# Optimization experiments

Hardware: AMD Instinct MI355X
Metric: run time of the kernel (lower is better)

The kernel has to match this reference:

```python
"""Two-layer hybrid decoder trunk with parallel head groups (Hymba-style).

Each layer: half-step SwiGLU FFN -> parallel token mixing (differential attention
head group + HGRN2 gated linear recurrence head group, one combined input projection,
outputs concatenated into one output projection) -> half-step SwiGLU FFN.
Pre-RMSNorm before every sub-layer, plain residual adds, final RMSNorm.

Inputs:  x (BATCH, SEQ, D_MODEL) float32 plus stacked per-layer parameters.
Output:  (BATCH, SEQ, D_MODEL).
"""
import math
import jax, jax.numpy as jnp
from jax import lax

D_MODEL = 2048
BATCH = 2
SEQ = 8192
DEPTH = 2

ATTN_WIDTH = D_MODEL // 2
HGRN_WIDTH = D_MODEL - ATTN_WIDTH
ATTN_HEADS = 8
ATTN_HEAD_DIM = ATTN_WIDTH // (2 * ATTN_HEADS)
ATTN_V_DIM = 2 * ATTN_HEAD_DIM
HGRN_EXPAND = 128
HGRN_HEADS = HGRN_WIDTH // HGRN_EXPAND
HGRN_KEY_DIM = HGRN_EXPAND
HGRN_VAL_DIM = HGRN_WIDTH // HGRN_HEADS
D_FF = int(math.ceil(8 * D_MODEL / 3 / 256)) * 256
IN_WIDTH = 3 * ATTN_WIDTH + 4 * HGRN_WIDTH
SPLITS = (ATTN_WIDTH, 2 * ATTN_WIDTH, 3 * ATTN_WIDTH,
          3 * ATTN_WIDTH + HGRN_WIDTH, 3 * ATTN_WIDTH + 2 * HGRN_WIDTH,
          3 * ATTN_WIDTH + 3 * HGRN_WIDTH)
Q_BLOCK = 128
CHUNK = 64
NORM_EPS = 1e-6
SUBLN_EPS = 1e-5


def rmsnorm(x, w, eps=NORM_EPS):
    x32 = x.astype(jnp.float32)
    y = x32 * lax.rsqrt(jnp.mean(x32 * x32, axis=-1, keepdims=True) + eps)
    return (y * w.astype(jnp.float32)).astype(x.dtype)


def swiglu(h, w_gate, w_up, w_down):
    return (jax.nn.silu(h @ w_gate) * (h @ w_up)) @ w_down


def diff_attention(q, k, v, lam):
    '''Causal differential attention, NoPE.
    q, k: (B, S, H, 2, d); v: (B, S, H, 2d); lam: scalar. Returns (B, S, H, 2d).'''
    B, S, H, _, d = q.shape
    nb = S // Q_BLOCK
    q_blocks = jnp.moveaxis((q * (d ** -0.5)).reshape(B, nb, Q_BLOCK, H, 2, d), 1, 0)
    key_pos = jnp.arange(S)

    def one_block(args):
        blk, qb = args
        q_pos = blk * Q_BLOCK + jnp.arange(Q_BLOCK)
        s = jnp.einsum('bqhcd,bkhcd->bhcqk', qb, k, preferred_element_type=jnp.float32)
        causal = key_pos[None, :] <= q_pos[:, None]
        p = jax.nn.softmax(jnp.where(causal, s, -jnp.inf), axis=-1)
        p_diff = p[:, :, 0] - lam * p[:, :, 1]
        return jnp.einsum('bhqk,bkhv->bqhv', p_diff.astype(v.dtype), v)

    o = lax.map(one_block, (jnp.arange(nb), q_blocks))
    return jnp.moveaxis(o, 0, 1).reshape(B, S, H, v.shape[-1])


def hgrn2_chunked(q, z_f, i, lb):
    '''HGRN2 recurrence S_t = diag(f_t) S_{t-1} + (1 - f_t)^T i_t, o_t = q_t S_t,
    f_t = lb + (1 - lb) sigmoid(z_t), evaluated chunkwise.
    q, z_f: (B, S, H, dk); i: (B, S, H, dv); lb: (H, dk). Returns (B, S, H, dv) f32.'''
    f32 = jnp.float32
    q = q.astype(f32)
    z = z_f.astype(f32)
    v = i.astype(f32)
    lb = lb.astype(f32)
    log_f = jnp.logaddexp(jnp.log(lb), jnp.log1p(-lb) + jax.nn.log_sigmoid(z))
    k = (1.0 - lb) * jax.nn.sigmoid(-z)
    B, S, H, dk = q.shape
    dv = v.shape[-1]
    n = S // CHUNK

    def to_chunks(t):
        return t.reshape(B, n, CHUNK, H, t.shape[-1]).transpose(1, 0, 3, 2, 4)

    mask = jnp.tril(jnp.ones((CHUNK, CHUNK), dtype=bool))

    def step(state, inp):
        qc, gc, kc, vc = inp
        b = jnp.cumsum(gc, axis=2)
        o_inter = jnp.einsum('bhtk,bhkv->bhtv', qc * jnp.exp(b), state)
        rel = b[:, :, :, None, :] - b[:, :, None, :, :]
        decay = jnp.exp(jnp.where(mask[:, :, None], rel, -jnp.inf))
        scores = jnp.einsum('bhtk,bhtsk,bhsk->bhts', qc, decay, kc)
        o_intra = jnp.einsum('bhts,bhsv->bhtv', scores, vc)
        b_last = b[:, :, -1:, :]
        state = (jnp.exp(b_last[:, :, 0, :])[..., None] * state
                 + jnp.einsum('bhsk,bhsv->bhkv', kc * jnp.exp(b_last - b), vc))
        return state, o_inter + o_intra

    state0 = jnp.zeros((B, H, dk, dv), f32)
    _, o = lax.scan(step, state0, (to_chunks(q), to_chunks(log_f), to_chunks(k), to_chunks(v)))
    return o.transpose(1, 0, 3, 2, 4).reshape(B, S, H, dv)


def hybrid_mixer(h, w_in, lq1, lk1, lq2, lk2, subln_w, lb, gnorm_w, w_out, layer_idx):
    '''Parallel head groups: differential attention || HGRN2, one in/out projection.'''
    B, S, _ = h.shape
    proj = h @ w_in
    q_a, k_a, v_a, q_h, f_h, i_h, g_h = jnp.split(proj, SPLITS, axis=-1)

    lambda_init = 0.8 - 0.6 * math.exp(-0.3 * layer_idx)
    lam = (jnp.exp(jnp.sum(lq1.astype(jnp.float32) * lk1.astype(jnp.float32)))
           - jnp.exp(jnp.sum(lq2.astype(jnp.float32) * lk2.astype(jnp.float32)))
           + lambda_init)
    attn = diff_attention(q_a.reshape(B, S, ATTN_HEADS, 2, ATTN_HEAD_DIM),
                          k_a.reshape(B, S, ATTN_HEADS, 2, ATTN_HEAD_DIM),
                          v_a.reshape(B, S, ATTN_HEADS, ATTN_V_DIM), lam)
    attn = (rmsnorm(attn, subln_w, SUBLN_EPS) * (1.0 - lambda_init)).reshape(B, S, ATTN_WIDTH)

    rec = hgrn2_chunked(q_h.reshape(B, S, HGRN_HEADS, HGRN_KEY_DIM),
                        f_h.reshape(B, S, HGRN_HEADS, HGRN_KEY_DIM),
                        i_h.reshape(B, S, HGRN_HEADS, HGRN_VAL_DIM),
                        lb.reshape(HGRN_HEADS, HGRN_KEY_DIM))
    rec = rmsnorm(rec.reshape(B, S, HGRN_WIDTH).astype(h.dtype), gnorm_w) * jax.nn.silu(g_h)

    return jnp.concatenate([attn.astype(h.dtype), rec], axis=-1) @ w_out


def setup_inputs(seed: int = 0) -> dict:
    key = jax.random.key(seed)
    ks = jax.random.split(key, 20)
    f32 = jnp.float32

    def nrm(k, shape, scale):
        return jax.random.normal(k, shape, f32) * scale

    def gain(k, shape):
        return 1.0 + 0.02 * jax.random.normal(k, shape, f32)

    L, D, F = DEPTH, D_MODEL, D_FF
    return {
        'x': nrm(ks[0], (BATCH, SEQ, D), 1.0),
        'ffn1_norm': gain(ks[1], (L, D)),
        'ffn1_w_gate': nrm(ks[2], (L, D, F), D ** -0.5),
        'ffn1_w_up': nrm(ks[3], (L, D, F), D ** -0.5),
        'ffn1_w_down': nrm(ks[4], (L, F, D), F ** -0.5),
        'mix_norm': gain(ks[5], (L, D)),
        'w_in': nrm(ks[6], (L, D, IN_WIDTH), D ** -0.5),
        'lambda_q1': nrm(ks[7], (L, ATTN_HEAD_DIM), 0.1),
        'lambda_k1': nrm(ks[8], (L, ATTN_HEAD_DIM), 0.1),
        'lambda_q2': nrm(ks[9], (L, ATTN_HEAD_DIM), 0.1),
        'lambda_k2': nrm(ks[10], (L, ATTN_HEAD_DIM), 0.1),
        'attn_subln': gain(ks[11], (L, ATTN_V_DIM)),
        'hgrn_lower_bounds': nrm(ks[12], (L, HGRN_HEADS * HGRN_KEY_DIM), 0.5),
        'hgrn_out_norm': gain(ks[13], (L, HGRN_WIDTH)),
        'w_out': nrm(ks[14], (L, D, D), D ** -0.5),
        'ffn2_norm': gain(ks[15], (L, D)),
        'ffn2_w_gate': nrm(ks[16], (L, D, F), D ** -0.5),
        'ffn2_w_up': nrm(ks[17], (L, D, F), D ** -0.5),
        'ffn2_w_down': nrm(ks[18], (L, F, D), F ** -0.5),
        'final_norm': gain(ks[19], (D,)),
    }


def reference(x, ffn1_norm, ffn1_w_gate, ffn1_w_up, ffn1_w_down, mix_norm, w_in,
              lambda_q1, lambda_k1, lambda_q2, lambda_k2, attn_subln, hgrn_lower_bounds,
              hgrn_out_norm, w_out, ffn2_norm, ffn2_w_gate, ffn2_w_up, ffn2_w_down,
              final_norm):
    lb_all = jnp.cumsum(jax.nn.softmax(hgrn_lower_bounds.astype(jnp.float32), axis=0), axis=0)
    lb_all = jnp.clip(lb_all - lb_all[0:1], 0.0, 1.0)
    for l in range(DEPTH):
        x = x + 0.5 * swiglu(rmsnorm(x, ffn1_norm[l]), ffn1_w_gate[l], ffn1_w_up[l], ffn1_w_down[l])
        x = x + hybrid_mixer(rmsnorm(x, mix_norm[l]), w_in[l], lambda_q1[l], lambda_k1[l],
                             lambda_q2[l], lambda_k2[l], attn_subln[l], lb_all[l],
                             hgrn_out_norm[l], w_out[l], l)
        x = x + 0.5 * swiglu(rmsnorm(x, ffn2_norm[l]), ffn2_w_gate[l], ffn2_w_up[l], ffn2_w_down[l])
    return rmsnorm(x, final_norm)
```

## Files before the change

### kernel.hip

```cpp
#include <hip/hip_runtime.h>
#include <hip/hip_bf16.h>
#include <hip/hip_cooperative_groups.h>
#include <cstdio>
#include <cstdint>
#include <cmath>
namespace cg = cooperative_groups;
namespace pg8 {
#define PG8_LAS __attribute__((address_space(3)))
typedef unsigned short bf16_t;
typedef short bf16x8 __attribute__((ext_vector_type(8)));
typedef float f32x4 __attribute__((ext_vector_type(4)));
typedef unsigned u32x4 __attribute__((ext_vector_type(4)));
constexpr int BM = 256, BK = 64, HALF = 128, HTB = HALF * BK * 2  , STAGE_BYTES = 8 * HTB, NXCD = 8, WGM = 8;

__host__ __device__ __forceinline__ int lds_byte(int r, int c) { const int st = (r >> 4) * 2 + (c >> 5), rr = r & 15, cc = c & 31, ob = rr * 64 + cc * 2; return st * 1024 + (ob ^ (((ob >> 9) & 1) << 5)); }
__host__ __device__ __forceinline__ void stage_rc(int b, int& R, int& C) { const int st = b / 1024, sb = b % 1024, swz = sb ^ (((sb >> 9) & 1) << 5); R = (st >> 1) * 16 + swz / 64; C = (st & 1) * 32 + (swz % 64) / 2; }
__host__ __device__ __forceinline__ int perm32(int rho) { const int n = rho >> 4, i = rho & 15; return 8 * (i >> 2) + 4 * n + (i & 3); }

struct Unit { int pm, pn; };
__host__ __device__ __forceinline__ size_t toff(int m, int k, int nt) { return ((size_t)((m >> 8) * nt + (k >> 6)) * 256 + (m & 255)) * 64 + (k & 63); }
struct Gemm { const bf16_t* A; const bf16_t* Bt; int M, N, K; };

struct StaticOrder {
    int nM, nN, nwg, G, c;
// ... 120 lines not shown
                for (int bj = 0; bj < 2; ++bj) { const u32x4 b = bs[m][bj];
                    const f32x4 b0 = {__builtin_bit_cast(float, b.x << 16), __builtin_bit_cast(float, b.x & 0xffff0000u), __builtin_bit_cast(float, b.y << 16), __builtin_bit_cast(float, b.y & 0xffff0000u)};
                    const f32x4 b1 = {__builtin_bit_cast(float, b.z << 16), __builtin_bit_cast(float, b.z & 0xffff0000u), __builtin_bit_cast(float, b.w << 16), __builtin_bit_cast(float, b.w & 0xffff0000u)};
                    const f32x4 o0 = b0 + acc[ai][bj][m][0] * alpha, o1 = b1 + acc[ai][bj][m][1] * alpha;
                    ss += (o0[0] * o0[0] + o0[1] * o0[1]) + (o0[2] * o0[2] + o0[3] * o0[3]) + (o1[0] * o1[0] + o1[1] * o1[1]) + (o1[2] * o1[2] + o1[3] * o1[3]);
                    u32x4 w; w.x = cvt_pk_bf16(o0[0], o0[1]); w.y = cvt_pk_bf16(o0[2], o0[3]); w.z = cvt_pk_bf16(o1[0], o1[1]); w.w = cvt_pk_bf16(o1[2], o1[3]);
                    *(u32x4*)(xb + toff(row, col0 + bj * HALF, ldc >> 6)) = w; }
                ss += shx(ss, fr + 16 * fq, 16); ss += shx(ss, fr + 16 * fq, 32);
                if (fq == 0) ssq[(size_t)row * 32 + u.pn * 4 + wc] = ss; }
            asm volatile("" ::: "memory");
        }
    }
};

template <class Epi, class Sched, bool ALIGN_EPI = false, bool SP2 = false>
__device__ __forceinline__ void gemm_phase(PG8_LAS unsigned char* lds, const Gemm g, const Sched& S, const Epi& E) {
    int tid_o = threadIdx.x; asm volatile("" : "+v"(tid_o));
    const int tid = tid_o, wid = __builtin_amdgcn_readfirstlane(tid >> 6), lane = tid & 63, wr = wid >> 2, wc = wid & 3, fr = lane & 15, fq = lane >> 4;
    const int K = g.K, nt = K / BK;
    unsigned voffA[2], voffB[2];
#pragma unroll
    for (int i = 0; i < 2; ++i) { int R, C; stage_rc(tid * 16 + i * 8192, R, C); const int Rb = Epi::PERM ? ((R & ~31) + perm32(R & 31)) : R;
        voffA[i] = (unsigned)(R * BK + C) * 2u; voffB[i] = (unsigned)(Rb * BK + C) * 2u; }
    const size_t kstep = (size_t)(BK * 2), kstepB = (size_t)BM * BK * 2;
    const size_t hstep = (size_t)HALF * K * 2, hstepB = (size_t)HALF * BK * 2;
    const size_t tstep = 2 * hstep;
    const unsigned ldsw = (unsigned)wid * 1024u;
    const int aoff = lds_byte(wr * 64 + fr, fq * 8), boff = lds_byte(wc * 32 + fr, fq * 8);
#define PG8_SA(b, h) (((b) * 2 + (h)) * HTB)
#define PG8_SB(b, h) ((4 + (b) * 2 + (h)) * HTB)
#define PG8_STAGE(bufoff, gbase, voff) do { _Pragma("unroll") for (int _i = 0; _i < 2; ++_i) \
        __builtin_amdgcn_global_load_lds((const unsigned*)((const char*)(gbase) + (voff)[_i]), (PG8_LAS unsigned*)(lds + (bufoff) + ldsw + _i * 8192), 16, 0, 0); } while (0)
// ... 165 lines not shown
      asm volatile("ds_read_b64_tr_b16 %0,%1 offset:%c2":"=&v"(lo[ks]):"v"(vb),"i"(d0*4096+ks*1024):"memory");
      asm volatile("ds_read_b64_tr_b16 %0,%1 offset:%c2":"=&v"(hi[ks]):"v"(vb),"i"(d0*4096+ks*1024+512):"memory");}
    asm volatile("s_waitcnt lgkmcnt(0)":::"memory");SBAR();
    #define PK(k) (bf16x8){lo[k][0],lo[k][1],lo[k][2],lo[k][3],hi[k][0],hi[k][1],hi[k][2],hi[k][3]}
    o[d0]=__builtin_amdgcn_mfma_f32_32x32x16_bf16(pa0,PK(0),o[d0],0,0,0);
    o[d0]=__builtin_amdgcn_mfma_f32_32x32x16_bf16(pa1,PK(1),o[d0],0,0,0);
    o[d0]=__builtin_amdgcn_mfma_f32_32x32x16_bf16(pa2,PK(2),o[d0],0,0,0);
    o[d0]=__builtin_amdgcn_mfma_f32_32x32x16_bf16(pa3,PK(3),o[d0],0,0,0);
    #undef PK
  }
}

#ifndef ATTN_STORE16
#define ATTN_STORE16(p,v) (*(u32x4*)(p)=(v))
#endif
template<int THRL> __device__ __forceinline__ void attn_unit(int b,int qcol,int kcol,int vcol,int ocol,int qb,const bf16*__restrict__ P,bf16*__restrict__ O,char*shm){
  int tid_o=threadIdx.x; asm volatile("":"+v"(tid_o)); const int tid=tid_o,lane=tid&63,r32=lane&31,hi=lane>>5; const int wid=__builtin_amdgcn_readfirstlane(tid>>6);
  const long rowbase=(long)b*SEQ; const int q0=qb*QB;
  const bf16*Qw=P+(rowbase+q0+wid*QBLK)*PIN+qcol;
  const bf16*Kh=P+rowbase*PIN+kcol,*Vh=P+rowbase*PIN+vcol;
  const unsigned lds0=(unsigned)(uintptr_t)shm;
  float*wsf=(float*)(shm+LDS_WS)+wid*64;
  const bf16*ksrc=Kh+(long)lane*PIN+wid*8;
  const bf16*vsrc=Vh+(long)(16*(wid&3)+(lane>>2))*PIN+(wid>>2)*32+(lane&3)*8;
  const unsigned kdst=lds0+LDS_K+wid*1024, vdst=lds0+LDS_V+wid*1024;
  #define DMA_K(t,slot) glds16(ksrc+(long)(t)*KVBLK*PIN,(unsigned)__builtin_amdgcn_readfirstlane(kdst+(slot)))
  #define DMA_V(t,slot) do{ glds16(vsrc+(long)(t)*KVBLK*PIN,(unsigned)__builtin_amdgcn_readfirstlane(vdst+2*(slot))); glds16(vsrc+(long)(t)*KVBLK*PIN+64,(unsigned)__builtin_amdgcn_readfirstlane(vdst+2*(slot)+SLOTB)); }while(0)
  const int vb0=(int)(lds0+LDS_V)+((lane>>4)&1)*32+(lane&3)*8+(4*hi+((lane&15)>>2))*64;
  const char*Kbase=shm+LDS_K; bf16x8 kf[8];
  const lds_cptr shm3=(lds_cptr)shm; const lds_cptr kp0=shm3+LDS_K+hi*1024+r32*16; const lds_cptr vp0=shm3+LDS_V+((lane>>4)&1)*32+(lane&3)*8+(4*hi+((lane&15)>>2))*64;
  const int NT=(q0+QB)/KVBLK;
  DMA_K(0,0);DMA_V(0,0);DMA_K(1,SLOTB);
// ... 187 lines not shown
#define XB_TOPGEN   3392
#define XCD_BAR_WORDS 3456
#define XB_SPIN_CAP (1u << 18)

__device__ __forceinline__ unsigned xb_ld(unsigned* p)              { return __hip_atomic_load(p, __ATOMIC_RELAXED, __HIP_MEMORY_SCOPE_AGENT); }
__device__ __forceinline__ unsigned xb_add(unsigned* p, unsigned v) { return __hip_atomic_fetch_add(p, v, __ATOMIC_RELAXED, __HIP_MEMORY_SCOPE_AGENT); }
__device__ __forceinline__ unsigned xb_xcc_id() { return (unsigned)__builtin_amdgcn_s_getreg((3 << 11) | 20) & 0xFu; }
#define XB_SPIN(cond, bar) do { unsigned _sp = 0; while (cond) { __builtin_amdgcn_s_sleep(1); \
    if ((++_sp & 255u) == 0u) { if (xb_ld(&(bar)[XB_TMO])) break; if (_sp > XB_SPIN_CAP) { atomicAdd(&(bar)[XB_TMO], 1u); break; } } } } while (0)

struct XcdBarrier {
    unsigned* bar; unsigned x;
    volatile LAS unsigned* st;
};

__device__ __forceinline__ XcdBarrier xcd_barrier_post(unsigned* bar, volatile LAS unsigned* st) {
    XcdBarrier b; b.bar = bar; b.x = xb_xcc_id(); b.st = st;
    if (threadIdx.x == 0) (void)xb_add(&bar[XB_XCNT(b.x)], 1u);
    return b;
}
__device__ __forceinline__ void xcd_barrier_complete(unsigned* bar, unsigned x, unsigned& nloc, unsigned& nx) {
    const unsigned G = gridDim.x * gridDim.y * gridDim.z;
    unsigned sum, cnt, mine, sp = 0u;
    for (;;) {
        sum = 0u; cnt = 0u; mine = 0u;
#pragma unroll
        for (unsigned j = 0; j < 16; ++j) { const unsigned c = xb_ld(&bar[XB_XCNT(j)]); sum += c; cnt += (c > 0u) ? 1u : 0u; mine = (j == x) ? c : mine; }
        if (sum == G) break;
        __builtin_amdgcn_s_sleep(1);
        if ((++sp & 255u) == 0u) { if (xb_ld(&bar[XB_TMO])) break; if (sp > XB_SPIN_CAP) { atomicAdd(&bar[XB_TMO], 1u); break; } }
    }
    nloc = mine > 0u ? mine : 1u; nx = cnt > 0u ? cnt : 1u;
}

__device__ __forceinline__ void xcd_barrier(const XcdBarrier& b) {
    asm volatile("s_waitcnt vmcnt(0)" ::: "memory");
    __syncthreads();
    if (threadIdx.x == 0) {
        unsigned* bar = b.bar;
        __builtin_amdgcn_s_waitcnt(0);
        unsigned nloc = b.st[0], nx = b.st[1];
        if (nloc == 0u) { xcd_barrier_complete(bar, b.x, nloc, nx); b.st[0] = nloc; b.st[1] = nx; }
        const unsigned old = xb_add(&bar[XB_XSUB(b.x)], 1u);
        const unsigned gen = old / nloc;
        if (old + 1u == (gen + 1u) * nloc) {
            __builtin_amdgcn_fence(__ATOMIC_RELEASE, "agent");
            asm volatile("s_waitcnt vmcnt(0)" ::: "memory");
            const unsigned og = xb_add(&bar[XB_TOP], 1u);
            const unsigned tg = og / nx;
            if (og + 1u == (tg + 1u) * nx) xb_add(&bar[XB_TOPGEN], 1u);
            else XB_SPIN(xb_ld(&bar[XB_TOPGEN]) == tg, bar);
            __builtin_amdgcn_fence(__ATOMIC_ACQUIRE, "agent");
            xb_add(&bar[XB_XGEN(b.x)], 1u);
// ... 131 lines not shown

constexpr int HG_TOT = 0, HG_A1 = 2048, HG_A2 = HG_A1 + 64 * 272, HG_B1 = HG_A2 + 64 * 272, HG_VT = HG_B1 + 64 * 272, HG_P = HG_VT + 128 * 144, HG_END = HG_P + 64 * 144;
constexpr int HG_B3T = 2048;
static_assert(HG_B3T + 128 * 144 <= HG_VT && HG_END <= RING_BYTES, "HGRN LDS map");
struct HgRaw { unsigned zq[16], vv[8]; };
template <int PASS>
__device__ __forceinline__ void hg_load(HgRaw& R, int unit, const bf16* proj, int tid) {
    const int bh = unit >> 7, c = unit & 127, b = bh >> 3, h = bh & 7; const size_t row0 = (size_t)b * SEQ + (size_t)c * 64; const int k = tid & 127, tg = tid >> 7;
    const bf16* pz = proj + (row0 + 16 * tg) * INW + h * 128 + k;
#pragma unroll
    for (int j = 0; j < 16; ++j) { const unsigned z = pz[(size_t)j * INW + C_FH]; const unsigned q = (PASS == 3) ? pz[(size_t)j * INW + C_QH] : 0u; R.zq[j] = z | (q << 16); }
#pragma unroll
    for (int j = 0; j < 8; ++j) { const unsigned a = pz[(size_t)(2 * j) * INW + C_IH], b2 = pz[(size_t)(2 * j + 1) * INW + C_IH]; R.vv[j] = a | (b2 << 16); }
}
template <int PASS>
__device__ __forceinline__ void hgrn_chunk_unit(const HgRaw& R, int unit, const bf16* proj, bf16* Lbuf, float* dec, const bf16* ST, bf16* rec, const float* lbsrc, int layer, LAS unsigned char* lds, int tid) {
    const int bh = unit >> 7, c = unit & 127, b = bh >> 3, h = bh & 7;
    const size_t row0 = (size_t)b * SEQ + (size_t)c * 64;
    const int k = tid & 127, tg = tid >> 7, lane = tid & 63, w = __builtin_amdgcn_readfirstlane(tid >> 6), fr = lane & 15, fq = lane >> 4;
    LAS float* TOT = (LAS float*)(lds + HG_TOT);
    const float lb = hgrn_lb(lbsrc, layer, h * 128 + k);
    float bcum[16], kk[16], qv[16];
    {   float run = 0.f;
#pragma unroll
        for (int j = 0; j < 16; ++j) { const float z = __builtin_bit_cast(float, R.zq[j] << 16);
            if (PASS == 3) qv[j] = __builtin_bit_cast(float, R.zq[j] & 0xffff0000u);
            const float e = __expf(-z); const float sg = 1.0f / (1.0f + e);
            const float f = fmaxf(lb + (1.0f - lb) * sg, 1e-26f);
            kk[j] = (1.0f - lb) * (e * sg);
            run += __logf(f); bcum[j] = run; }
        TOT[tg * 128 + k] = run;
    }
    {   v4u o0, o1;
        o0.x = R.vv[0]; o0.y = R.vv[1]; o0.z = R.vv[2]; o0.w = R.vv[3]; o1.x = R.vv[4]; o1.y = R.vv[5]; o1.z = R.vv[6]; o1.w = R.vv[7];
        *(LAS v4u*)(lds + HG_VT + k * 144 + tg * 32) = o0; *(LAS v4u*)(lds + HG_VT + k * 144 + tg * 32 + 16) = o1;
    }
    __syncthreads();
    const float t0 = TOT[k], t1 = TOT[128 + k], t2 = TOT[256 + k], t3 = TOT[384 + k];
    const float off = (tg > 0 ? t0 : 0.f) + (tg > 1 ? t1 : 0.f) + (tg > 2 ? t2 : 0.f);
    const float blast = (t0 + t1) + (t2 + t3);
    if (PASS == 1) {
        unsigned pkd[8];
#pragma unroll
        for (int j = 0; j < 16; j += 2) pkd[j >> 1] = pk2(kk[j] * __expf(blast - (off + bcum[j])), kk[j + 1] * __expf(blast - (off + bcum[j + 1])));
        *(LAS v4u*)(lds + HG_B3T + k * 144 + tg * 32) = (v4u){pkd[0], pkd[1], pkd[2], pkd[3]};
        *(LAS v4u*)(lds + HG_B3T + k * 144 + tg * 32 + 16) = (v4u){pkd[4], pkd[5], pkd[6], pkd[7]};
        if (tg == 0) dec[(size_t)unit * 128 + k] = __expf(blast);
        __syncthreads();
        bf16x8 yv[2];
#pragma unroll
        for (int ks = 0; ks < 2; ++ks) yv[ks] = *(const LAS bf16x8*)(lds + HG_VT + (16 * w + fr) * 144 + ks * 64 + fq * 16);
        bf16* Lu = Lbuf + (size_t)unit * 16384 + (size_t)(16 * w + fr) * 128 + 4 * fq;
#pragma unroll
        for (int xb = 0; xb < 8; ++xb) { f32x4 acc = {0.f, 0.f, 0.f, 0.f};
#pragma unroll
            for (int ks = 0; ks < 2; ++ks) { const bf16x8 xv = *(const LAS bf16x8*)(lds + HG_B3T + (16 * xb + fr) * 144 + ks * 64 + fq * 16);
                acc = __builtin_amdgcn_mfma_f32_16x16x32_bf16(xv, yv[ks], acc, 0, 0, 0); }
            *(GAS v2u*)(Lu + 16 * xb) = (v2u){pk2(acc[0], acc[1]), pk2(acc[2], acc[3])}; }
    } else {
        const float r = t0 + t1;
#pragma unroll
        for (int j = 0; j < 16; ++j) { const float bj = off + bcum[j]; const int t = 16 * tg + j;
            const float a1 = qv[j] * __expf(fminf(bj - r, 80.f)), a2 = qv[j] * __expf(bj), b1 = kk[j] * __expf(fminf(r - bj, 80.f));
            *(LAS unsigned short*)(lds + HG_A1 + t * 272 + k * 2) = (unsigned short)f2bf(a1);
            *(LAS unsigned short*)(lds + HG_A2 + t * 272 + k * 2) = (unsigned short)f2bf(a2);
            *(LAS unsigned short*)(lds + HG_B1 + t * 272 + k * 2) = (unsigned short)f2bf(b1); }
        bf16x8 sx[4];
#pragma unroll
        for (int ks = 0; ks < 4; ++ks) sx[ks] = *(const GAS bf16x8*)(ST + (size_t)unit * 16384 + (size_t)(16 * w + fr) * 128 + 32 * ks + 8 * fq);
        __syncthreads();
#pragma unroll
        for (int rep = 0; rep < 2; ++rep) { const int id = w + 8 * rep, sb = id >> 2, tb = id & 3;
            f32x4 acc = {0.f, 0.f, 0.f, 0.f};
            if (sb <= tb) {
#pragma unroll
                for (int ks = 0; ks < 4; ++ks) { const bf16x8 xv = *(const LAS bf16x8*)(lds + HG_B1 + (16 * sb + fr) * 272 + ks * 64 + fq * 16);
                    const bf16x8 yv = *(const LAS bf16x8*)(lds + HG_A1 + (16 * tb + fr) * 272 + ks * 64 + fq * 16);
                    acc = __builtin_amdgcn_mfma_f32_16x16x32_bf16(xv, yv, acc, 0, 0, 0); }
            }
            const int t = 16 * tb + fr, s0 = 16 * sb + 4 * fq;
            float pvv[4];
#pragma unroll
            for (int i = 0; i < 4; ++i) pvv[i] = (sb <= tb && s0 + i <= t) ? acc[i] : 0.f;
            *(LAS v2u*)(lds + HG_P + t * 144 + s0 * 2) = (v2u){pk2(pvv[0], pvv[1]), pk2(pvv[2], pvv[3])}; }
// ... 1 lines not shown
        bf16x8 vx[2];
#pragma unroll
        for (int ks = 0; ks < 2; ++ks) vx[ks] = *(const LAS bf16x8*)(lds + HG_VT + (16 * w + fr) * 144 + ks * 64 + fq * 16);
#pragma unroll
        for (int tb = 0; tb < 4; ++tb) { f32x4 acc = {0.f, 0.f, 0.f, 0.f};
#pragma unroll
            for (int ks = 0; ks < 2; ++ks) { const bf16x8 yv = *(const LAS bf16x8*)(lds + HG_P + (16 * tb + fr) * 144 + ks * 64 + fq * 16);
                acc = __builtin_amdgcn_mfma_f32_16x16x32_bf16(vx[ks], yv, acc, 0, 0, 0); }
#pragma unroll
            for (int ks = 0; ks < 4; ++ks) { const bf16x8 yv = *(const LAS bf16x8*)(lds + HG_A2 + (16 * tb + fr) * 272 + ks * 64 + fq * 16);
                acc = __builtin_amdgcn_mfma_f32_16x16x32_bf16(sx[ks], yv, acc, 0, 0, 0); }
            *(GAS v2u*)(rec + (row0 + 16 * tb + fr) * HW + h * 128 + 16 * w + 4 * fq) = (v2u){pk2(acc[0], acc[1]), pk2(acc[2], acc[3])}; }
    }
    __syncthreads();
}
__device__ __forceinline__ void hgrn_scan(int gtid, int nthreads, const bf16* Lbuf, const float* dec, bf16* ST) {
    typedef float f32x2 __attribute__((ext_vector_type(2)));
    for (int idx = gtid; idx < 16 * 8192; idx += nthreads) {
        const int bh = idx >> 13, e2 = (idx & 8191) * 2, kq = e2 & 127;
        const unsigned* Lp = (const unsigned*)(Lbuf + (size_t)bh * 128 * 16384 + e2); const float* dp = dec + (size_t)bh * 128 * 128 + kq; unsigned* sp = (unsigned*)(ST + (size_t)bh * 128 * 16384 + e2);
        f32x2 S = {0.f, 0.f};
#pragma unroll 8
        for (int c = 0; c < 128; ++c) { const unsigned lw = Lp[(size_t)c * 8192]; const f32x2 lv = {__builtin_bit_cast(float, lw << 16), __builtin_bit_cast(float, lw & 0xffff0000u)}; const f32x2 d = *(const GAS f32x2*)(dp + c * 128);
            sp[(size_t)c * 8192] = pk2(S.x, S.y); S = d * S + lv; }
    }
}

__device__ __forceinline__ void rstd_table(LAS float* tab, const float* ssq, int pm, float inv_n, float eps, int tid) {
    const int r = tid >> 1, hf = tid & 1; const f32x4* p = (const f32x4*)(ssq + (size_t)(pm * 256 + r) * 32 + hf * 16);
    const f32x4 a = p[0], b = p[1], c = p[2], d = p[3];
    const float q0 = ((a[0] + a[1]) + (a[2] + a[3])) + ((b[0] + b[1]) + (b[2] + b[3])), q1 = ((c[0] + c[1]) + (c[2] + c[3])) + ((d[0] + d[1]) + (d[2] + d[3]));
    float s = q0 + q1; s += shx(s, tid & 63, 1);
    if (hf == 0) tab[r] = __builtin_amdgcn_rsqf(s * inv_n + eps);
    __syncthreads();
}
#ifndef GEMM_ALIGN
#define GEMM_ALIGN true
#endif
#ifndef GEMM_SP2
// ... 1 lines not shown
#endif
constexpr int PH_PER_LAYER = 13, N_PHASES = 2 * PH_PER_LAYER + 1;

__global__ void __launch_bounds__(NTHREADS, 2) hymba_fwd(Args args) {
    extern __shared__ __attribute__((aligned(16))) unsigned char lds_raw[];
    LAS unsigned char* lds = (LAS unsigned char*)lds_raw;
    cg::grid_group grid = cg::this_grid();
    const int G = gridDim.x, bx = blockIdx.x;
    const int vcu = (G % 8 == 0) ? (bx % 8) * (G / 8) + bx / 8 : bx;
    const int NGW = G * NWAVES;
    unsigned char* ws = args.ws;
    const float* x_in = args.in[0];
    float* xres = args.out;
    bf16* XN = (bf16*)(ws + WS_XN); bf16* MIX = (bf16*)(ws + WS_MIX); bf16* BIG = (bf16*)(ws + WS_BIG); bf16* ATTO = (bf16*)(ws + WS_ATTO);
    float* SSQ = (float*)(ws + WS_SSQ);
    bf16* REC = (bf16*)xres; bf16* LBUF = (bf16*)xres;     bf16* ST = (bf16*)(ws + WS_ST); float* DEC = (float*)(ws + WS_DEC);
    bf16* Wgu1 = (bf16*)(ws + WS_WGU1); bf16* Wd1 = (bf16*)(ws + WS_WD1); bf16* Win = (bf16*)(ws + WS_WIN); bf16* Wout = (bf16*)(ws + WS_WOUT); bf16* Wgu2 = (bf16*)(ws + WS_WGU2); bf16* Wd2 = (bf16*)(ws + WS_WD2);

    LAS float* RTAB = (LAS float*)(lds + RING_BYTES + 1024);
    unsigned* barw = (unsigned*)(ws + WS_BAR);
    volatile LAS unsigned* bst = (volatile LAS unsigned*)(lds + RING_BYTES);
    if (threadIdx.x < 2) bst[threadIdx.x] = 0u;
    if (bx == 0 && args.ph_lo == 0) for (int i = threadIdx.x; i < 4096; i += NTHREADS) __hip_atomic_store(barw + i, 0u, __ATOMIC_RELAXED, __HIP_MEMORY_SCOPE_AGENT);
    __syncthreads();
#ifdef PROBE_MASK
    int probe_rep = 0;
#endif
    XcdBarrier xbar; xbar.bar = barw; xbar.x = 0; xbar.st = bst;
    for (int ph = args.ph_lo; ph < args.ph_hi; ++ph) {
        const int layer = ph / PH_PER_LAYER, p = (ph == N_PHASES - 1) ? 99 : ph % PH_PER_LAYER;
        if (p == 3 || p == 10 || (p == 8 && !HGRN_NAIVE)) continue;
        int tid_o = threadIdx.x; asm volatile("" : "+v"(tid_o));
        const int tid = tid_o;
#define PHASE_IDS const int lane = tid & 63, wave = __builtin_amdgcn_readfirstlane(tid >> 6), gw = vcu * NWAVES + wave; (void)lane; (void)wave; (void)gw;
        switch (p) {
        case 0: {
            PHASE_IDS
            LAS float* scr = (LAS float*)(lds + wave * 16384);
            const float* g1 = args.in[2] + (size_t)layer * DM * DFF; const float* u1 = args.in[3] + (size_t)layer * DM * DFF; const float* d1 = args.in[4] + (size_t)layer * DFF * DM;
            const float* wi = args.in[6] + (size_t)layer * DM * INW; const float* wo = args.in[14] + (size_t)layer * DM * DM;
            const float* g2 = args.in[16] + (size_t)layer * DM * DFF; const float* u2 = args.in[17] + (size_t)layer * DM * DFF; const float* d2 = args.in[18] + (size_t)layer * DFF * DM;
            const float* nw1 = args.in[1] + (size_t)layer * DM; const float* nw2 = args.in[5] + (size_t)layer * DM; const float* nw3 = args.in[15] + (size_t)layer * DM;
            constexpr int I_F = (DM / 64) * (DFF / 32), I_IN = (DM / 64) * (INW / 32), I_OUT = (DM / 64) * (DM / 32);
            constexpr int NITEMS = 6 * I_F + I_IN + I_OUT;
            for (int it = gw; it < NITEMS; it += NGW) {
                int r = it;
                if (r < I_F) { transpose_item(g1, DM, DFF, Wgu1, 1, nw1, scr, r, lane); continue; } r -= I_F;
                if (r < I_F) { transpose_item(u1, DM, DFF, Wgu1, 2, nw1, scr, r, lane); continue; } r -= I_F;
                if (r < I_F) { transpose_item(d1, DFF, DM, Wd1, 0, nullptr, scr, r, lane); continue; } r -= I_F;
                if (r < I_IN) { transpose_item(wi, DM, INW, Win, 0, nw2, scr, r, lane); continue; } r -= I_IN;
                if (r < I_OUT) { transpose_item(wo, DM, DM, Wout, 0, nullptr, scr, r, lane); continue; } r -= I_OUT;
                if (r < I_F) { transpose_item(g2, DM, DFF, Wgu2, 1, nw3, scr, r, lane); continue; } r -= I_F;
                if (r < I_F) { transpose_item(u2, DM, DFF, Wgu2, 2, nw3, scr, r, lane); continue; } r -= I_F;
                transpose_item(d2, DFF, DM, Wd2, 0, nullptr, scr, r, lane);
            }
            if (ph == 0) for (int m = gw; m < M; m += NGW) row_to_bf16_ssq(x_in + (size_t)m * DM, XN, m, SSQ + (size_t)m * 32, lane);
        } break;
        case 1: case 11: {
            pg8::Gemm g{XN, p == 1 ? Wgu1 : Wgu2, M, 2 * DFF, DM}; pg8::StaticOrder S; S.init(M, 2 * DFF, G, bx);
            const float* sq = SSQ + (size_t)(layer * 3 + (p == 1 ? 0 : 2)) * M * 32; pg8::Unit u0; S.next(0, u0); rstd_table(RTAB, sq, u0.pm, 1.0f / DM, NORM_EPS, tid);
            pg8::EpiSwiGLU E{BIG, DFF, sq, 1.0f / DM, NORM_EPS, RTAB, u0.pm};
            pg8::gemm_phase<pg8::EpiSwiGLU, pg8::StaticOrder, GEMM_ALIGN, GEMM_SP2>(lds, g, S, E);
        } break;
        case 2: case 12: case 9: {
            const bf16* A = (p == 9) ? MIX : BIG; const bf16* Bt = (p == 2) ? Wd1 : (p == 12) ? Wd2 : Wout; const int K = (p == 9) ? DM : DFF;
            pg8::Gemm g{A, Bt, M, DM, K}; pg8::StaticOrder S; S.init(M, DM, G, bx);
            pg8::EpiResidual E{XN, SSQ + (size_t)(layer * 3 + (p == 2 ? 1 : p == 9 ? 2 : 3)) * M * 32, DM, (p == 9) ? 1.0f : 0.5f};
            pg8::gemm_phase<pg8::EpiResidual, pg8::StaticOrder, GEMM_ALIGN, GEMM_SP2>(lds, g, S, E);
        } break;
        case 4: {
            pg8::Gemm g{XN, Win, M, INW, DM}; pg8::StaticOrder S; S.init(M, INW, G, bx);
            const float* sq = SSQ + (size_t)(layer * 3 + 1) * M * 32; pg8::Unit u0; S.next(0, u0); rstd_table(RTAB, sq, u0.pm, 1.0f / DM, NORM_EPS, tid);
            pg8::EpiProj E{BIG, INW, sq, 1.0f / DM, NORM_EPS, AW, attn_body::C2, RTAB, u0.pm};
            pg8::gemm_phase<pg8::EpiProj, pg8::StaticOrder, GEMM_ALIGN, GEMM_SP2>(lds, g, S, E);
        } break;
        case 5: {
            for (int i = vcu; i < 256; i += G) {
                const int gsel = i >> 3, s = i & 7; const int b = gsel >> 4, hc = gsel & 15, h = hc >> 1;
                for (int qi = 0; qi < 4; ++qi) { const int qb = (qi == 0) ? s : (qi == 1) ? 15 - s : (qi == 2) ? 16 + s : 31 - s;
                    attn_body::attn_unit<8>(b, C_QA + hc * 64, C_KA + hc * 64, C_VA + h * 128, hc * 128, qb, (const attn_body::bf16*)BIG, (attn_body::bf16*)ATTO, (char*)lds_raw); }
            }
            {   int tid2 = tid; asm volatile("" : "+v"(tid2));
#define tid tid2
                HgRaw cur, nxt; hg_load<1>(cur, vcu < 2048 ? vcu : 2047, BIG, tid);
                for (int u = vcu; u < 2048; u += G) { hg_load<1>(nxt, u + G < 2048 ? u + G : u, BIG, tid);
                    hgrn_chunk_unit<1>(cur, u, BIG, LBUF, DEC, ST, REC, args.in[12], layer, lds, tid); cur = nxt; } }
#undef tid
        } break;
        case 6: {
#if HGRN_NAIVE
            for (int item = bx; item < 16; item += G) hgrn_naive_item(item, BIG, REC, args.in[12], layer, lds, tid);
#else
            hgrn_scan(bx * NTHREADS + tid, G * NTHREADS, LBUF, DEC, ST);
#endif
        } break;
        case 7: {
#if !HGRN_NAIVE
            {
                PHASE_IDS
                const float sa = wave_sum(args.in[7][layer * 64 + lane] * args.in[8][layer * 64 + lane], lane), sb = wave_sum(args.in[9][layer * 64 + lane] * args.in[10][layer * 64 + lane], lane);
                const float li = lambda_init_of(layer), lam = __expf(sa) - __expf(sb) + li;
                for (int bc = vcu; bc < 256; bc += G) { const int b = bc >> 7, c = bc & 127;
                    HgRaw cur, nxt; hg_load<3>(cur, (b * 8) * 128 + c, BIG, tid);
                    for (int h = 0; h < 8; ++h) { const int u = (b * 8 + h) * 128 + c; hg_load<3>(nxt, h < 7 ? u + 128 : u, BIG, tid);
                        hgrn_chunk_unit<3>(cur, u, BIG, LBUF, DEC, ST, REC, args.in[12], layer, lds, tid); cur = nxt; }
                    asm volatile("s_waitcnt vmcnt(0)" ::: "memory"); __syncthreads();
                    const int row0 = b * SEQ + c * 64 + wave * 8;
                    for (int i = 0; i < 8; ++i) postmix_row(row0 + i, lam, 1.0f - li, ATTO, REC, BIG, args.in[11] + layer * 128, args.in[13] + (size_t)layer * HW, MIX, lane);
                }
            }
#endif
        } break;
        default: {
            PHASE_IDS
            for (int m = gw; m < M; m += NGW) rms_row_bf16_to_f32(XN, m, xres + (size_t)m * DM, args.in[19], lane);
        } break;
        }
        if (ph + 1 < args.ph_hi) {
            if (ph == args.ph_lo) { grid.sync(); xbar = xcd_barrier_post(barw, bst); }
            else xcd_barrier(xbar);
        }
#ifdef PROBE_MASK
        if (p < 32 && ((PROBE_MASK >> p) & 1) && !probe_rep && ph != args.ph_lo) { probe_rep = 1; --ph; } else probe_rep = 0;
#endif
    }
}

#ifndef HGRN_NAIVE
#define HGRN_NAIVE 0
#endif
#ifndef N_LAUNCH_MODE
#define N_LAUNCH_MODE 1
#endif
extern "C" void kernel_launch(void* const* d_in, const int* in_sizes, int n_in, void* d_out, int out_size, void* d_ws, size_t ws_size, hipStream_t stream) {
    static int grid = 0;
// ... 24 lines not shown
```

Measured before the change: 6.351 ms.

## Restructure HGRN chunk scan into segment-local running state plus coarse segment scan

Each workgroup now processes a segment of 8 consecutive chunks and carries the recurrent state in registers across them. It writes the per-chunk local prefix state and the cumulative decay directly, instead of writing per-chunk local contributions for a global 128-step sequential scan. The global scan phase now runs only over 16 segment summaries in fp32. Pass 3 reconstructs each chunk's full state as decay·segment_prefix + local_prefix. This is meant to cut the serial depth and memory traffic of the inter-chunk scan, at the cost of less parallelism in pass 1 (256 sequential segment units instead of 2048 chunk units) and extra scratch buffers carved out of the output buffer. Thread ids are also derived from the wave index plus mbcnt rather than threadIdx.x, and passed explicitly into the subroutines.

```diff
diff --git a/kernel.hip b/kernel.hip
--- a/kernel.hip
+++ b/kernel.hip
@@ -5,6 +5,7 @@
 #include <cstdint>
 #include <cmath>
 namespace cg = cooperative_groups;
+__device__ __forceinline__ int tid_from_wave(int wave_s) { unsigned m = ~0u; asm volatile("" : "+s"(m)); return wave_s * 64 + (int)__builtin_amdgcn_mbcnt_hi(m, __builtin_amdgcn_mbcnt_lo(m, 0u)); }
 namespace pg8 {
 #define PG8_LAS __attribute__((address_space(3)))
 typedef unsigned short bf16_t;
@@ -158,8 +159,8 @@
 };
 
 template <class Epi, class Sched, bool ALIGN_EPI = false, bool SP2 = false>
-__device__ __forceinline__ void gemm_phase(PG8_LAS unsigned char* lds, const Gemm g, const Sched& S, const Epi& E) {
-    int tid_o = threadIdx.x; asm volatile("" : "+v"(tid_o));
+__device__ __forceinline__ void gemm_phase(PG8_LAS unsigned char* lds, const Gemm g, const Sched& S, const Epi& E, int tid_in) {
+    int tid_o = tid_in; asm volatile("" : "+v"(tid_o));
     const int tid = tid_o, wid = __builtin_amdgcn_readfirstlane(tid >> 6), lane = tid & 63, wr = wid >> 2, wc = wid & 3, fr = lane & 15, fq = lane >> 4;
     const int K = g.K, nt = K / BK;
     unsigned voffA[2], voffB[2];
@@ -355,8 +356,8 @@
 #ifndef ATTN_STORE16
 #define ATTN_STORE16(p,v) (*(u32x4*)(p)=(v))
 #endif
-template<int THRL> __device__ __forceinline__ void attn_unit(int b,int qcol,int kcol,int vcol,int ocol,int qb,const bf16*__restrict__ P,bf16*__restrict__ O,char*shm){
-  int tid_o=threadIdx.x; asm volatile("":"+v"(tid_o)); const int tid=tid_o,lane=tid&63,r32=lane&31,hi=lane>>5; const int wid=__builtin_amdgcn_readfirstlane(tid>>6);
+template<int THRL> __device__ __forceinline__ void attn_unit(int b,int qcol,int kcol,int vcol,int ocol,int qb,const bf16*__restrict__ P,bf16*__restrict__ O,char*shm,int tid_in){
+  int tid_o=tid_in; asm volatile("":"+v"(tid_o)); const int tid=tid_o,lane=tid&63,r32=lane&31,hi=lane>>5; const int wid=__builtin_amdgcn_readfirstlane(tid>>6);
   const long rowbase=(long)b*SEQ; const int q0=qb*QB;
   const bf16*Qw=P+(rowbase+q0+wid*QBLK)*PIN+qcol;
   const bf16*Kh=P+rowbase*PIN+kcol,*Vh=P+rowbase*PIN+vcol;
@@ -574,9 +575,9 @@
     volatile LAS unsigned* st;
 };
 
-__device__ __forceinline__ XcdBarrier xcd_barrier_post(unsigned* bar, volatile LAS unsigned* st) {
+__device__ __forceinline__ XcdBarrier xcd_barrier_post(unsigned* bar, volatile LAS unsigned* st, int tid) {
     XcdBarrier b; b.bar = bar; b.x = xb_xcc_id(); b.st = st;
-    if (threadIdx.x == 0) (void)xb_add(&bar[XB_XCNT(b.x)], 1u);
+    if (tid == 0) (void)xb_add(&bar[XB_XCNT(b.x)], 1u);
     return b;
 }
 __device__ __forceinline__ void xcd_barrier_complete(unsigned* bar, unsigned x, unsigned& nloc, unsigned& nx) {
@@ -593,10 +594,10 @@
     nloc = mine > 0u ? mine : 1u; nx = cnt > 0u ? cnt : 1u;
 }
 
-__device__ __forceinline__ void xcd_barrier(const XcdBarrier& b) {
+__device__ __forceinline__ void xcd_barrier(const XcdBarrier& b, int tid) {
     asm volatile("s_waitcnt vmcnt(0)" ::: "memory");
     __syncthreads();
-    if (threadIdx.x == 0) {
+    if (tid == 0) {
         unsigned* bar = b.bar;
         __builtin_amdgcn_s_waitcnt(0);
         unsigned nloc = b.st[0], nx = b.st[1];
@@ -758,7 +759,7 @@
     for (int j = 0; j < 8; ++j) { const unsigned a = pz[(size_t)(2 * j) * INW + C_IH], b2 = pz[(size_t)(2 * j + 1) * INW + C_IH]; R.vv[j] = a | (b2 << 16); }
 }
 template <int PASS>
-__device__ __forceinline__ void hgrn_chunk_unit(const HgRaw& R, int unit, const bf16* proj, bf16* Lbuf, float* dec, const bf16* ST, bf16* rec, const float* lbsrc, int layer, LAS unsigned char* lds, int tid) {
+__device__ __forceinline__ void hgrn_chunk_unit(const HgRaw& R, int unit, const bf16* proj, f32x4 (&RS)[8], float& cumlog, float* Fseg, float* dseg, float* dec, bf16* ST, const bf16* Gseg, bf16* rec, const float* lbsrc, int layer, LAS unsigned char* lds, int tid) {
     const int bh = unit >> 7, c = unit & 127, b = bh >> 3, h = bh & 7;
     const size_t row0 = (size_t)b * SEQ + (size_t)c * 64;
     const int k = tid & 127, tg = tid >> 7, lane = tid & 63, w = __builtin_amdgcn_readfirstlane(tid >> 6), fr = lane & 15, fq = lane >> 4;
@@ -789,18 +790,26 @@
         for (int j = 0; j < 16; j += 2) pkd[j >> 1] = pk2(kk[j] * __expf(blast - (off + bcum[j])), kk[j + 1] * __expf(blast - (off + bcum[j + 1])));
         *(LAS v4u*)(lds + HG_B3T + k * 144 + tg * 32) = (v4u){pkd[0], pkd[1], pkd[2], pkd[3]};
         *(LAS v4u*)(lds + HG_B3T + k * 144 + tg * 32 + 16) = (v4u){pkd[4], pkd[5], pkd[6], pkd[7]};
-        if (tg == 0) dec[(size_t)unit * 128 + k] = __expf(blast);
+        LAS float* DL = (LAS float*)(lds + HG_P);
+        if (tg == 0) { dec[(size_t)unit * 128 + k] = __expf(cumlog); DL[k] = __expf(blast); }
+        cumlog += blast;
+        if (tg == 0 && (unit & 7) == 7) dseg[(size_t)(unit >> 3) * 128 + k] = __expf(cumlog);
         __syncthreads();
         bf16x8 yv[2];
 #pragma unroll
         for (int ks = 0; ks < 2; ++ks) yv[ks] = *(const LAS bf16x8*)(lds + HG_VT + (16 * w + fr) * 144 + ks * 64 + fq * 16);
-        bf16* Lu = Lbuf + (size_t)unit * 16384 + (size_t)(16 * w + fr) * 128 + 4 * fq;
+        bf16* Pu = ST + (size_t)unit * 16384 + (size_t)(16 * w + fr) * 128 + 4 * fq;
 #pragma unroll
         for (int xb = 0; xb < 8; ++xb) { f32x4 acc = {0.f, 0.f, 0.f, 0.f};
 #pragma unroll
             for (int ks = 0; ks < 2; ++ks) { const bf16x8 xv = *(const LAS bf16x8*)(lds + HG_B3T + (16 * xb + fr) * 144 + ks * 64 + fq * 16);
                 acc = __builtin_amdgcn_mfma_f32_16x16x32_bf16(xv, yv[ks], acc, 0, 0, 0); }
-            *(GAS v2u*)(Lu + 16 * xb) = (v2u){pk2(acc[0], acc[1]), pk2(acc[2], acc[3])}; }
+            *(GAS v2u*)(Pu + 16 * xb) = (v2u){pk2(RS[xb][0], RS[xb][1]), pk2(RS[xb][2], RS[xb][3])};
+            const f32x4 dl = *(const LAS f32x4*)(DL + 16 * xb + 4 * fq);
+            RS[xb] = dl * RS[xb] + acc; }
+        if ((unit & 7) == 7) { float* Fu = Fseg + (size_t)(unit >> 3) * 16384 + (size_t)(16 * w + fr) * 128 + 4 * fq;
+#pragma unroll
+            for (int xb = 0; xb < 8; ++xb) *(GAS f32x4*)(Fu + 16 * xb) = RS[xb]; }
     } else {
         const float r = t0 + t1;
 #pragma unroll
@@ -811,7 +820,15 @@
             *(LAS unsigned short*)(lds + HG_B1 + t * 272 + k * 2) = (unsigned short)f2bf(b1); }
         bf16x8 sx[4];
 #pragma unroll
-        for (int ks = 0; ks < 4; ++ks) sx[ks] = *(const GAS bf16x8*)(ST + (size_t)unit * 16384 + (size_t)(16 * w + fr) * 128 + 32 * ks + 8 * fq);
+        for (int ks = 0; ks < 4; ++ks) { const size_t eo = (size_t)(16 * w + fr) * 128 + 32 * ks + 8 * fq;
+            const v4u pl = *(const GAS v4u*)(ST + (size_t)unit * 16384 + eo), gl = *(const GAS v4u*)(Gseg + (size_t)(unit >> 3) * 16384 + eo);
+            const f32x4 d0 = *(const GAS f32x4*)(dec + (size_t)unit * 128 + 32 * ks + 8 * fq), d1 = *(const GAS f32x4*)(dec + (size_t)unit * 128 + 32 * ks + 8 * fq + 4);
+            v4u so;
+            so.x = pk2(d0[0] * __builtin_bit_cast(float, gl.x << 16) + __builtin_bit_cast(float, pl.x << 16), d0[1] * __builtin_bit_cast(float, gl.x & 0xffff0000u) + __builtin_bit_cast(float, pl.x & 0xffff0000u));
+            so.y = pk2(d0[2] * __builtin_bit_cast(float, gl.y << 16) + __builtin_bit_cast(float, pl.y << 16), d0[3] * __builtin_bit_cast(float, gl.y & 0xffff0000u) + __builtin_bit_cast(float, pl.y & 0xffff0000u));
+            so.z = pk2(d1[0] * __builtin_bit_cast(float, gl.z << 16) + __builtin_bit_cast(float, pl.z << 16), d1[1] * __builtin_bit_cast(float, gl.z & 0xffff0000u) + __builtin_bit_cast(float, pl.z & 0xffff0000u));
+            so.w = pk2(d1[2] * __builtin_bit_cast(float, gl.w << 16) + __builtin_bit_cast(float, pl.w << 16), d1[3] * __builtin_bit_cast(float, gl.w & 0xffff0000u) + __builtin_bit_cast(float, pl.w & 0xffff0000u));
+            sx[ks] = __builtin_bit_cast(bf16x8, so); }
         __syncthreads();
 #pragma unroll
         for (int rep = 0; rep < 2; ++rep) { const int id = w + 8 * rep, sb = id >> 2, tb = id & 3;
@@ -843,15 +860,15 @@
     }
     __syncthreads();
 }
-__device__ __forceinline__ void hgrn_scan(int gtid, int nthreads, const bf16* Lbuf, const float* dec, bf16* ST) {
+__device__ __forceinline__ void hgrn_scan(int gtid, int nthreads, const float* Fseg, const float* dseg, bf16* Gseg) {
     typedef float f32x2 __attribute__((ext_vector_type(2)));
     for (int idx = gtid; idx < 16 * 8192; idx += nthreads) {
         const int bh = idx >> 13, e2 = (idx & 8191) * 2, kq = e2 & 127;
-        const unsigned* Lp = (const unsigned*)(Lbuf + (size_t)bh * 128 * 16384 + e2); const float* dp = dec + (size_t)bh * 128 * 128 + kq; unsigned* sp = (unsigned*)(ST + (size_t)bh * 128 * 16384 + e2);
+        const float* Fp = Fseg + (size_t)bh * 16 * 16384 + e2; const float* dp = dseg + (size_t)bh * 16 * 128 + kq; unsigned* gp = (unsigned*)(Gseg + (size_t)bh * 16 * 16384 + e2);
         f32x2 S = {0.f, 0.f};
-#pragma unroll 8
-        for (int c = 0; c < 128; ++c) { const unsigned lw = Lp[(size_t)c * 8192]; const f32x2 lv = {__builtin_bit_cast(float, lw << 16), __builtin_bit_cast(float, lw & 0xffff0000u)}; const f32x2 d = *(const GAS f32x2*)(dp + c * 128);
-            sp[(size_t)c * 8192] = pk2(S.x, S.y); S = d * S + lv; }
+#pragma unroll
+        for (int sg = 0; sg < 16; ++sg) { const f32x2 lv = *(const GAS f32x2*)(Fp + (size_t)sg * 16384); const f32x2 d = *(const GAS f32x2*)(dp + sg * 128);
+            gp[(size_t)sg * 8192] = pk2(S.x, S.y); S = d * S + lv; }
     }
 }
 
@@ -883,12 +900,13 @@
     float* xres = args.out;
     bf16* XN = (bf16*)(ws + WS_XN); bf16* MIX = (bf16*)(ws + WS_MIX); bf16* BIG = (bf16*)(ws + WS_BIG); bf16* ATTO = (bf16*)(ws + WS_ATTO);
     float* SSQ = (float*)(ws + WS_SSQ);
-    bf16* REC = (bf16*)xres; bf16* LBUF = (bf16*)xres;     bf16* ST = (bf16*)(ws + WS_ST); float* DEC = (float*)(ws + WS_DEC);
+    bf16* REC = (bf16*)xres; bf16* GSEG = (bf16*)((unsigned char*)xres + (64u << 20)); float* FSEG = (float*)((unsigned char*)xres + (96u << 20)); float* DSEG = (float*)((unsigned char*)xres + (120u << 20));     bf16* ST = (bf16*)(ws + WS_ST); float* DEC = (float*)(ws + WS_DEC);
     bf16* Wgu1 = (bf16*)(ws + WS_WGU1); bf16* Wd1 = (bf16*)(ws + WS_WD1); bf16* Win = (bf16*)(ws + WS_WIN); bf16* Wout = (bf16*)(ws + WS_WOUT); bf16* Wgu2 = (bf16*)(ws + WS_WGU2); bf16* Wd2 = (bf16*)(ws + WS_WD2);
 
     LAS float* RTAB = (LAS float*)(lds + RING_BYTES + 1024);
     unsigned* barw = (unsigned*)(ws + WS_BAR);
     volatile LAS unsigned* bst = (volatile LAS unsigned*)(lds + RING_BYTES);
+    const int wave_s = __builtin_amdgcn_readfirstlane((int)threadIdx.x >> 6);
     if (threadIdx.x < 2) bst[threadIdx.x] = 0u;
     if (bx == 0 && args.ph_lo == 0) for (int i = threadIdx.x; i < 4096; i += NTHREADS) __hip_atomic_store(barw + i, 0u, __ATOMIC_RELAXED, __HIP_MEMORY_SCOPE_AGENT);
     __syncthreads();
@@ -899,7 +917,7 @@
     for (int ph = args.ph_lo; ph < args.ph_hi; ++ph) {
         const int layer = ph / PH_PER_LAYER, p = (ph == N_PHASES - 1) ? 99 : ph % PH_PER_LAYER;
         if (p == 3 || p == 10 || (p == 8 && !HGRN_NAIVE)) continue;
-        int tid_o = threadIdx.x; asm volatile("" : "+v"(tid_o));
+        int tid_o = tid_from_wave(wave_s); asm volatile("" : "+v"(tid_o));
         const int tid = tid_o;
 #define PHASE_IDS const int lane = tid & 63, wave = __builtin_amdgcn_readfirstlane(tid >> 6), gw = vcu * NWAVES + wave; (void)lane; (void)wave; (void)gw;
         switch (p) {
@@ -929,38 +947,43 @@
             pg8::Gemm g{XN, p == 1 ? Wgu1 : Wgu2, M, 2 * DFF, DM}; pg8::StaticOrder S; S.init(M, 2 * DFF, G, bx);
             const float* sq = SSQ + (size_t)(layer * 3 + (p == 1 ? 0 : 2)) * M * 32; pg8::Unit u0; S.next(0, u0); rstd_table(RTAB, sq, u0.pm, 1.0f / DM, NORM_EPS, tid);
             pg8::EpiSwiGLU E{BIG, DFF, sq, 1.0f / DM, NORM_EPS, RTAB, u0.pm};
-            pg8::gemm_phase<pg8::EpiSwiGLU, pg8::StaticOrder, GEMM_ALIGN, GEMM_SP2>(lds, g, S, E);
+            pg8::gemm_phase<pg8::EpiSwiGLU, pg8::StaticOrder, GEMM_ALIGN, GEMM_SP2>(lds, g, S, E, tid);
         } break;
         case 2: case 12: case 9: {
             const bf16* A = (p == 9) ? MIX : BIG; const bf16* Bt = (p == 2) ? Wd1 : (p == 12) ? Wd2 : Wout; const int K = (p == 9) ? DM : DFF;
             pg8::Gemm g{A, Bt, M, DM, K}; pg8::StaticOrder S; S.init(M, DM, G, bx);
             pg8::EpiResidual E{XN, SSQ + (size_t)(layer * 3 + (p == 2 ? 1 : p == 9 ? 2 : 3)) * M * 32, DM, (p == 9) ? 1.0f : 0.5f};
-            pg8::gemm_phase<pg8::EpiResidual, pg8::StaticOrder, GEMM_ALIGN, GEMM_SP2>(lds, g, S, E);
+            pg8::gemm_phase<pg8::EpiResidual, pg8::StaticOrder, GEMM_ALIGN, GEMM_SP2>(lds, g, S, E, tid);
         } break;
         case 4: {
             pg8::Gemm g{XN, Win, M, INW, DM}; pg8::StaticOrder S; S.init(M, INW, G, bx);
             const float* sq = SSQ + (size_t)(layer * 3 + 1) * M * 32; pg8::Unit u0; S.next(0, u0); rstd_table(RTAB, sq, u0.pm, 1.0f / DM, NORM_EPS, tid);
             pg8::EpiProj E{BIG, INW, sq, 1.0f / DM, NORM_EPS, AW, attn_body::C2, RTAB, u0.pm};
-            pg8::gemm_phase<pg8::EpiProj, pg8::StaticOrder, GEMM_ALIGN, GEMM_SP2>(lds, g, S, E);
+            pg8::gemm_phase<pg8::EpiProj, pg8::StaticOrder, GEMM_ALIGN, GEMM_SP2>(lds, g, S, E, tid);
         } break;
         case 5: {
             for (int i = vcu; i < 256; i += G) {
                 const int gsel = i >> 3, s = i & 7; const int b = gsel >> 4, hc = gsel & 15, h = hc >> 1;
                 for (int qi = 0; qi < 4; ++qi) { const int qb = (qi == 0) ? s : (qi == 1) ? 15 - s : (qi == 2) ? 16 + s : 31 - s;
-                    attn_body::attn_unit<8>(b, C_QA + hc * 64, C_KA + hc * 64, C_VA + h * 128, hc * 128, qb, (const attn_body::bf16*)BIG, (attn_body::bf16*)ATTO, (char*)lds_raw); }
+                    attn_body::attn_unit<8>(b, C_QA + hc * 64, C_KA + hc * 64, C_VA + h * 128, hc * 128, qb, (const attn_body::bf16*)BIG, (attn_body::bf16*)ATTO, (char*)lds_raw, tid); }
             }
             {   int tid2 = tid; asm volatile("" : "+v"(tid2));
 #define tid tid2
-                HgRaw cur, nxt; hg_load<1>(cur, vcu < 2048 ? vcu : 2047, BIG, tid);
-                for (int u = vcu; u < 2048; u += G) { hg_load<1>(nxt, u + G < 2048 ? u + G : u, BIG, tid);
-                    hgrn_chunk_unit<1>(cur, u, BIG, LBUF, DEC, ST, REC, args.in[12], layer, lds, tid); cur = nxt; } }
+                int vcu5 = vcu; asm volatile("" : "+s"(vcu5));
+                for (int sgm = vcu5; sgm < 256; sgm += G) {
+                    f32x4 RS[8]; float cumlog = 0.f;
+#pragma unroll
+                    for (int xb = 0; xb < 8; ++xb) RS[xb] = (f32x4){0.f, 0.f, 0.f, 0.f};
+                    HgRaw cur, nxt; hg_load<1>(cur, sgm * 8, BIG, tid);
+                    for (int j = 0; j < 8; ++j) { const int u = sgm * 8 + j; hg_load<1>(nxt, j < 7 ? u + 1 : u, BIG, tid);
+                        hgrn_chunk_unit<1>(cur, u, BIG, RS, cumlog, FSEG, DSEG, DEC, ST, GSEG, REC, args.in[12], layer, lds, tid); cur = nxt; } } }
 #undef tid
         } break;
         case 6: {
 #if HGRN_NAIVE
             for (int item = bx; item < 16; item += G) hgrn_naive_item(item, BIG, REC, args.in[12], layer, lds, tid);
 #else
-            hgrn_scan(bx * NTHREADS + tid, G * NTHREADS, LBUF, DEC, ST);
+            hgrn_scan(bx * NTHREADS + tid, G * NTHREADS, FSEG, DSEG, GSEG);
 #endif
         } break;
         case 7: {
@@ -972,7 +995,7 @@
                 for (int bc = vcu; bc < 256; bc += G) { const int b = bc >> 7, c = bc & 127;
                     HgRaw cur, nxt; hg_load<3>(cur, (b * 8) * 128 + c, BIG, tid);
                     for (int h = 0; h < 8; ++h) { const int u = (b * 8 + h) * 128 + c; hg_load<3>(nxt, h < 7 ? u + 128 : u, BIG, tid);
-                        hgrn_chunk_unit<3>(cur, u, BIG, LBUF, DEC, ST, REC, args.in[12], layer, lds, tid); cur = nxt; }
+                        { f32x4 RSd[8]; float cld = 0.f; hgrn_chunk_unit<3>(cur, u, BIG, RSd, cld, FSEG, DSEG, DEC, ST, GSEG, REC, args.in[12], layer, lds, tid); } cur = nxt; }
                     asm volatile("s_waitcnt vmcnt(0)" ::: "memory"); __syncthreads();
                     const int row0 = b * SEQ + c * 64 + wave * 8;
                     for (int i = 0; i < 8; ++i) postmix_row(row0 + i, lam, 1.0f - li, ATTO, REC, BIG, args.in[11] + layer * 128, args.in[13] + (size_t)layer * HW, MIX, lane);
@@ -986,8 +1009,8 @@
         } break;
         }
         if (ph + 1 < args.ph_hi) {
-            if (ph == args.ph_lo) { grid.sync(); xbar = xcd_barrier_post(barw, bst); }
-            else xcd_barrier(xbar);
+            if (ph == args.ph_lo) { grid.sync(); xbar = xcd_barrier_post(barw, bst, tid); }
+            else xcd_barrier(xbar, tid);
         }
 #ifdef PROBE_MASK
         if (p < 32 && ((PROBE_MASK >> p) & 1) && !probe_rep && ph != args.ph_lo) { probe_rep = 1; --ph; } else probe_rep = 0;
```

Measured after the change: 6.327 ms. No clear change (-0.4%).
